# Kernel tuning notes

Measured on AMD Instinct MI355X. Metric: run time of the kernel, lower is better.

The kernel has to match this reference:

```python
"""Bidirectional hybrid encoder trunk: DEPTH layers of parallel head groups.

Each layer (sandwich RMSNorm around both sub-layers):
  h   = RMSNorm_pre(x)
  p   = h @ W_in   (one combined projection, columns partitioned among head groups)
  A: order-2 bidirectional Hyena on 256 channels (width-3 centred short conv, implicit
     FFN filters x exponential-decay window, FFT long convolutions, two gates)
  B: GQA, 8 query heads / 2 kv heads of 64, per-head q/k RMSNorm, 2-D axial rotary
  C: MLA, 4 heads, q rank 256, kv rank 128, nope 64 + decoupled shared rotary key 32, v 64
  y   = concat(RMSNorm(A), RMSNorm(B), RMSNorm(C)) @ W_out
  x  += RMSNorm_post(y)
  x  += RMSNorm_post(ConvGLU(RMSNorm_pre(x)))   gelu(dwconv3(h W_g)) * dwconv3(h W_u) -> W_down
Input x: (BATCH, SEQ, D_MODEL) float32. Output: (BATCH, SEQ, D_MODEL).
"""
import math
import jax, jax.numpy as jnp
from jax import lax
import numpy as np

D_MODEL = 1024
BATCH = 2
SEQ = 8192
DEPTH = 2

GRID_W = 64
Q_BLOCK = 128
NORM_EPS = 1e-6
ROPE_THETA = 10000.0

HY_D = 256
HY_ORDER = 2
HY_EMB = 33
HY_BANDS = (HY_EMB - 1) // 2
HY_FILTER_HIDDEN = 64
HY_DECAY_TARGET = 1e-2
HY_FAST_DECAY_PCT = 0.3
HY_SLOW_DECAY_PCT = 1.5

GQA_HEADS = 8
GQA_KV_HEADS = 2
GQA_HEAD_DIM = 64

MLA_HEADS = 4
MLA_Q_RANK = 256
MLA_KV_RANK = 128
MLA_NOPE_DIM = 64
MLA_ROPE_DIM = 32
MLA_V_DIM = 64

D_MIX = HY_D + GQA_HEADS * GQA_HEAD_DIM + MLA_HEADS * MLA_V_DIM

D_FF = 2816

IN_SPLITS = ((HY_ORDER + 1) * HY_D, GQA_HEADS * GQA_HEAD_DIM, GQA_KV_HEADS * GQA_HEAD_DIM,
             GQA_KV_HEADS * GQA_HEAD_DIM, MLA_Q_RANK, MLA_KV_RANK, MLA_ROPE_DIM)
D_IN = 1952


F32 = jnp.float32


def rms_norm(x, g):
    xf = x.astype(F32)
    y = xf * lax.rsqrt(jnp.mean(xf * xf, axis=-1, keepdims=True) + NORM_EPS)
    return (y * g.astype(F32)).astype(x.dtype)


def dwconv3(x, w, b):
    xp = jnp.pad(x, ((0, 0), (1, 1), (0, 0)))
    return xp[:, :-2] * w[0] + xp[:, 1:-1] * w[1] + xp[:, 2:] * w[2] + b


def axial_rope_tables(row_idx, col_idx, rot_dim):
    n_axis = rot_dim // 4
    inv = ROPE_THETA ** (-jnp.arange(n_axis, dtype=F32) / n_axis)
    ang = jnp.concatenate([row_idx[:, None].astype(F32) * inv,
                           col_idx[:, None].astype(F32) * inv], axis=-1)
    return jnp.cos(ang), jnp.sin(ang)


def apply_rope(x, cos, sin):
    x1, x2 = jnp.split(x.astype(F32), 2, axis=-1)
    return jnp.concatenate([x1 * cos - x2 * sin, x1 * sin + x2 * cos], axis=-1).astype(x.dtype)


def hyena_position_features(L):
    t = jnp.linspace(0.0, 1.0, L, dtype=F32)[:, None]
    w = 2.0 * math.pi * jnp.arange(L, dtype=F32)[:, None] / L
    f = jnp.linspace(1e-4, HY_BANDS - 1, HY_BANDS, dtype=F32)[None, :]
    z = jnp.concatenate([t, jnp.cos(f * w), -jnp.sin(f * w)], axis=-1)
    max_decay = math.log(HY_DECAY_TARGET) / HY_FAST_DECAY_PCT
    min_decay = math.log(HY_DECAY_TARGET) / HY_SLOW_DECAY_PCT
    deltas = jnp.linspace(min_decay, max_decay, HY_D, dtype=F32)
    window = jnp.exp(-t * jnp.abs(deltas)[None, :])
    return z, window


def hyena_filters(z, window, w1, b1, f1, w2, b2, f2, w3):
    h = jnp.sin(f1.astype(F32) * (z @ w1.astype(F32) + b1.astype(F32)))
    h = jnp.sin(f2.astype(F32) * (h @ w2.astype(F32) + b2.astype(F32)))
    h = (h @ w3.astype(F32)).reshape(-1, HY_ORDER, 2, HY_D)
    return h * window[:, None, None, :]


def bidir_fftconv(u, h_fwd, h_bwd, skip):
    L = u.shape[1]
    k = jnp.concatenate([h_fwd, h_bwd[::-1]], axis=0)
    uf = jnp.fft.rfft(u.astype(F32), n=2 * L, axis=1)
    kf = jnp.fft.rfft(k, axis=0)
    y = jnp.fft.irfft(uf * kf[None], n=2 * L, axis=1)[:, :L]
    return (y + u.astype(F32) * skip.astype(F32)).astype(u.dtype)


def hyena_mixer(u, conv_w, conv_b, filters, skip):
    uc = dwconv3(u, conv_w, conv_b)
    v, x1, x2 = jnp.split(uc, 3, axis=-1)
    z = v
    for i, gate in enumerate((x1, x2)):
        z = gate * bidir_fftconv(z, filters[:, i, 0], filters[:, i, 1], skip[i])
    return z


def gqa_attention(q, k, v, scale):
    B, L, Hq, d = q.shape
    Hkv = k.shape[2]
    G = Hq // Hkv
    nb = L // Q_BLOCK
    qb = q.reshape(B, nb, Q_BLOCK, Hkv, G, d).transpose(1, 0, 3, 4, 2, 5)

    def one_block(qi):
        s = jnp.einsum('bkgqd,bskd->bkgqs', qi, k, preferred_element_type=F32) * scale
        p = jax.nn.softmax(s, axis=-1).astype(v.dtype)
        return jnp.einsum('bkgqs,bskd->bkgqd', p, v)

    o = lax.map(one_block, qb)
    return o.transpose(1, 0, 4, 2, 3, 5).reshape(B, L, Hq * d)


def mla_attention(q_nope, q_pe, k_nope, k_pe, v, scale):
    B, L, H, dn = q_nope.shape
    dr = q_pe.shape[-1]
    dv = v.shape[-1]
    nb = L // Q_BLOCK
    qn = q_nope.reshape(B, nb, Q_BLOCK, H, dn).transpose(1, 0, 3, 2, 4)
    qr = q_pe.reshape(B, nb, Q_BLOCK, H, dr).transpose(1, 0, 3, 2, 4)

    def one_block(args):
        qn_i, qr_i = args
        s = (jnp.einsum('bhqd,bshd->bhqs', qn_i, k_nope, preferred_element_type=F32)
             + jnp.einsum('bhqr,bsr->bhqs', qr_i, k_pe, preferred_element_type=F32)) * scale
        p = jax.nn.softmax(s, axis=-1).astype(v.dtype)
        return jnp.einsum('bhqs,bshd->bhqd', p, v)

    o = lax.map(one_block, (qn, qr))
    return o.transpose(1, 0, 3, 2, 4).reshape(B, L, H * dv)


def setup_inputs(seed: int = 0) -> dict:
    key = jax.random.key(seed)
    ks = jax.random.split(key, 30)

    def nrm(k, shape, scale):
        return jax.random.normal(k, shape, F32) * scale

    def gain(k, n):
        return 1.0 + 0.05 * jax.random.normal(k, (DEPTH, n), F32)

    hy_cols = (HY_ORDER + 1) * HY_D
    return {
        'x': nrm(ks[0], (BATCH, SEQ, D_MODEL), 1.0),
        'mix_pre_norm': gain(ks[1], D_MODEL),
        'w_in': nrm(ks[2], (DEPTH, D_MODEL, D_IN), D_MODEL ** -0.5),
        'hy_conv_w': nrm(ks[3], (DEPTH, 3, hy_cols), 3 ** -0.5),
        'hy_conv_b': nrm(ks[4], (DEPTH, hy_cols), 0.01),
        'hy_filt_w1': nrm(ks[5], (DEPTH, HY_EMB, HY_FILTER_HIDDEN), HY_EMB ** -0.5),
        'hy_filt_b1': nrm(ks[6], (DEPTH, HY_FILTER_HIDDEN), 0.1),
        'hy_filt_freq1': gain(ks[7], HY_FILTER_HIDDEN),
        'hy_filt_w2': nrm(ks[8], (DEPTH, HY_FILTER_HIDDEN, HY_FILTER_HIDDEN), HY_FILTER_HIDDEN ** -0.5),
        'hy_filt_b2': nrm(ks[9], (DEPTH, HY_FILTER_HIDDEN), 0.1),
        'hy_filt_freq2': gain(ks[10], HY_FILTER_HIDDEN),
        'hy_filt_w3': nrm(ks[11], (DEPTH, HY_FILTER_HIDDEN, HY_ORDER * 2 * HY_D), HY_FILTER_HIDDEN ** -0.5),
        'hy_skip': nrm(ks[12], (DEPTH, HY_ORDER, HY_D), 0.5),
        'gqa_q_norm': gain(ks[13], GQA_HEAD_DIM),
        'gqa_k_norm': gain(ks[14], GQA_HEAD_DIM),
        'mla_q_a_norm': gain(ks[15], MLA_Q_RANK),
        'mla_w_uq': nrm(ks[16], (DEPTH, MLA_Q_RANK, MLA_HEADS * (MLA_NOPE_DIM + MLA_ROPE_DIM)), MLA_Q_RANK ** -0.5),
        'mla_kv_a_norm': gain(ks[17], MLA_KV_RANK),
        'mla_w_ukv': nrm(ks[18], (DEPTH, MLA_KV_RANK, MLA_HEADS * (MLA_NOPE_DIM + MLA_V_DIM)), MLA_KV_RANK ** -0.5),
        'hy_out_norm': gain(ks[19], HY_D),
        'gqa_out_norm': gain(ks[20], GQA_HEADS * GQA_HEAD_DIM),
        'mla_out_norm': gain(ks[21], MLA_HEADS * MLA_V_DIM),
        'w_out': nrm(ks[22], (DEPTH, D_MIX, D_MODEL), D_MIX ** -0.5),
        'mix_post_norm': gain(ks[23], D_MODEL),
        'ffn_pre_norm': gain(ks[24], D_MODEL),
        'w_up': nrm(ks[25], (DEPTH, D_MODEL, 2 * D_FF), D_MODEL ** -0.5),
        'ffn_conv_w': nrm(ks[26], (DEPTH, 3, 2 * D_FF), 3 ** -0.5),
        'ffn_conv_b': nrm(ks[27], (DEPTH, 2 * D_FF), 0.01),
        'w_down': nrm(ks[28], (DEPTH, D_FF, D_MODEL), D_FF ** -0.5),
        'ffn_post_norm': gain(ks[29], D_MODEL),
    }


def reference(x, mix_pre_norm, w_in, hy_conv_w, hy_conv_b, hy_filt_w1, hy_filt_b1, hy_filt_freq1,
              hy_filt_w2, hy_filt_b2, hy_filt_freq2, hy_filt_w3, hy_skip, gqa_q_norm, gqa_k_norm,
              mla_q_a_norm, mla_w_uq, mla_kv_a_norm, mla_w_ukv, hy_out_norm, gqa_out_norm,
              mla_out_norm, w_out, mix_post_norm, ffn_pre_norm, w_up, ffn_conv_w, ffn_conv_b,
              w_down, ffn_post_norm):
    B, L, _ = x.shape
    rows = L // GRID_W
    row_idx = jnp.broadcast_to(jnp.arange(rows)[:, None], (rows, GRID_W)).reshape(L)
    col_idx = jnp.broadcast_to(jnp.arange(GRID_W)[None, :], (rows, GRID_W)).reshape(L)

    cos_g, sin_g = axial_rope_tables(row_idx, col_idx, GQA_HEAD_DIM)
    cos_m, sin_m = axial_rope_tables(row_idx, col_idx, MLA_ROPE_DIM)
    z_pos, window = hyena_position_features(L)
    offsets = [int(o) for o in np.cumsum(IN_SPLITS)[:-1]]

    for l in range(DEPTH):
        h = rms_norm(x, mix_pre_norm[l])
        proj = h @ w_in[l]
        hy_in, gq, gk, gv, mq, mkv, mkr = jnp.split(proj, offsets, axis=-1)

        filters = hyena_filters(z_pos, window, hy_filt_w1[l], hy_filt_b1[l], hy_filt_freq1[l],
                                hy_filt_w2[l], hy_filt_b2[l], hy_filt_freq2[l], hy_filt_w3[l])
        y_hy = hyena_mixer(hy_in, hy_conv_w[l], hy_conv_b[l], filters, hy_skip[l])

        q = rms_norm(gq.reshape(B, L, GQA_HEADS, GQA_HEAD_DIM), gqa_q_norm[l])
        k = rms_norm(gk.reshape(B, L, GQA_KV_HEADS, GQA_HEAD_DIM), gqa_k_norm[l])
        q = apply_rope(q, cos_g[:, None, :], sin_g[:, None, :])
        k = apply_rope(k, cos_g[:, None, :], sin_g[:, None, :])
        v = gv.reshape(B, L, GQA_KV_HEADS, GQA_HEAD_DIM)
        y_gqa = gqa_attention(q, k, v, GQA_HEAD_DIM ** -0.5)

        cq = rms_norm(mq, mla_q_a_norm[l])
        qm = (cq @ mla_w_uq[l]).reshape(B, L, MLA_HEADS, MLA_NOPE_DIM + MLA_ROPE_DIM)
        q_nope, q_pe = jnp.split(qm, [MLA_NOPE_DIM], axis=-1)
        q_pe = apply_rope(q_pe, cos_m[:, None, :], sin_m[:, None, :])
        ckv = rms_norm(mkv, mla_kv_a_norm[l])
        kv = (ckv @ mla_w_ukv[l]).reshape(B, L, MLA_HEADS, MLA_NOPE_DIM + MLA_V_DIM)
        k_nope, v_m = jnp.split(kv, [MLA_NOPE_DIM], axis=-1)
        k_pe = apply_rope(mkr, cos_m, sin_m)
        y_mla = mla_attention(q_nope, q_pe, k_nope, k_pe, v_m,
                              (MLA_NOPE_DIM + MLA_ROPE_DIM) ** -0.5)

        groups = jnp.concatenate([rms_norm(y_hy, hy_out_norm[l]),
                                  rms_norm(y_gqa, gqa_out_norm[l]),
                                  rms_norm(y_mla, mla_out_norm[l])], axis=-1)
        x = x + rms_norm(groups @ w_out[l], mix_post_norm[l])

        h = rms_norm(x, ffn_pre_norm[l])
        up = dwconv3(h @ w_up[l], ffn_conv_w[l], ffn_conv_b[l])
        gate, val = jnp.split(up, 2, axis=-1)
        f = (jax.nn.gelu(gate, approximate=True) * val) @ w_down[l]
        x = x + rms_norm(f, ffn_post_norm[l])
    return x
```

## Files before the change

### kernel.hip

```cpp
#include <hip/hip_runtime.h>
#include <hip/hip_cooperative_groups.h>
#include <cstdio>
#include <cstdint>
namespace cg = cooperative_groups;

typedef unsigned short bf16_t;
typedef short bf16x8 __attribute__((ext_vector_type(8)));
typedef float f32x4 __attribute__((ext_vector_type(4)));
typedef float f32x16 __attribute__((ext_vector_type(16)));
typedef unsigned u32x2 __attribute__((ext_vector_type(2)));
typedef unsigned u32x4 __attribute__((ext_vector_type(4)));

#define DI __device__ __forceinline__
#ifndef REP_ATTN
#define REP_ATTN 1
#endif
#ifndef REP_HY
#define REP_HY 1
#endif
#ifndef REP_GEMM
#define REP_GEMM 1
#endif
#ifndef REP_PRO
#define REP_PRO 1
#endif
#ifndef REP_SYNC
#define REP_SYNC 1
#endif
#define XSYNC() do { _Pragma("unroll 1") for (int r_ = 0; r_ < REP_SYNC; ++r_) xcd_barrier(xb); } while (0)
#ifndef REP_EW
#define REP_EW 1
#endif
constexpr int L_ = 8192, T_ = 16384, NTHR = 512;
constexpr size_t MiB = 1u << 20;
constexpr size_t O_WIN = 0, O_WUQ = 8 * MiB, O_WUKV = 8 * MiB + 384 * 1024, O_RQ = 8 * MiB + 640 * 1024, O_RKV = 8 * MiB + 704 * 1024;
constexpr size_t O_BAR = 8 * MiB + 768 * 1024;
constexpr size_t O_WOUT = 9 * MiB, O_WUP = 13 * MiB, O_WDOWN = 35 * MiB, O_H2 = 46 * MiB;
constexpr size_t O_R1 = 50 * MiB;
constexpr size_t O_HYT = 114 * MiB;
constexpr size_t O_PROJB = 162 * MiB;
constexpr size_t O_HYOUT = 186 * MiB;
constexpr size_t O_QG = 199 * MiB, O_KG = 215 * MiB, O_VGT = 219 * MiB, O_QM = 223 * MiB, O_KM = 235 * MiB, O_VMT = 247 * MiB;
constexpr size_t O_XN = 223 * MiB;
constexpr size_t LDS_BYTES = 150 * 1024;

struct Params { const float* in[30]; float* out; unsigned char* ws; };

typedef __bf16 bf16v2_t __attribute__((ext_vector_type(2)));
typedef float f32v2_t __attribute__((ext_vector_type(2)));
DI bf16_t f2bf(float x) { const __bf16 b = (__bf16)x; return __builtin_bit_cast(bf16_t, b); }
DI float bf2f(bf16_t v) { return __uint_as_float(((unsigned)v) << 16); }
DI unsigned pack2(float lo, float hi) { const f32v2_t v = {lo, hi}; const bf16v2_t b = __builtin_convertvector(v, bf16v2_t); return __builtin_bit_cast(unsigned, b); }
DI float wave_sum(float v) {
#pragma unroll
    for (int o = 32; o >= 1; o >>= 1) v += __shfl_xor(v, o);
    return v;
}
DI int tid_fresh() { int t = threadIdx.x; asm volatile("" : "+v"(t)); return t; }
DI int perm16(int t) { return (t & ~15) | (t & 3) | (((t >> 3) & 1) << 2) | (((t >> 2) & 1) << 3); }

DI void convT(unsigned char* lds, const float* __restrict__ W, int K, int N, int Npad, const float* __restrict__ gain, bf16_t* __restrict__ dst, int mode) {
    float* tile = (float*)lds;
    const int tid = tid_fresh();
    const int nkt = K >> 6, nnt = Npad >> 6;
    for (int u = blockIdx.x; u < nkt * nnt; u += gridDim.x) {
        const int kt = u % nkt, ntile = u / nkt;
        const int k0 = kt * 64, n0 = ntile * 64;
        int src0 = n0;
        if (mode == 1) { const int jt = n0 >> 7, half = (n0 >> 6) & 1; src0 = half ? 2816 + 64 * jt : 64 * jt; }
        const bool valid = (mode == 1) || (n0 < N);
#pragma unroll
        for (int i = 0; i < 8; ++i) {
            const int kk = (tid >> 6) + 8 * i, nn = tid & 63;
// ... 128 lines not shown
        if (want_xn) {
            s2 = wave_sum(s2);
            const float r2 = rsqrtf(s2 * (1.0f / 1024.0f) + 1e-6f);
#pragma unroll
            for (int i = 0; i < 4; ++i) { u32x2 w; w.x = pack2(v[i][0] * r2, v[i][1] * r2); w.y = pack2(v[i][2] * r2, v[i][3] * r2); *(u32x2*)(xn + ro + i * 256 + lane * 4) = w; }
        }
    }
}

DI int swz128(int row, int chunk) { return row * 128 + ((chunk ^ ((row >> 1) & 7)) << 4); }

template <bool OVL, class Epi>
DI void gemm_phase(unsigned char* lds, const bf16_t* __restrict__ A, int lda, const bf16_t* __restrict__ Bt, int K, int nMt, int nNt, const Epi& epi) {
    typedef __attribute__((address_space(3))) unsigned char lds_uc;
    lds_uc* ldsl = (lds_uc*)lds;
    const int tid = tid_fresh(), lane = tid & 63, wid = tid >> 6, wm = wid & 3, wn = wid >> 2;
    const int r16 = lane & 15, q4 = lane >> 4;
    const int nk = K >> 6;
    const int xr = (r16 >> 1) & 7;
    const int ab0 = (64 * wm + r16) * 128 + ((q4 ^ xr) << 4), ab1 = (64 * wm + r16) * 128 + (((4 + q4) ^ xr) << 4);
    const int bb0 = 32768 + (64 * wn + r16) * 128 + ((q4 ^ xr) << 4), bb1 = 32768 + (64 * wn + r16) * 128 + (((4 + q4) ^ xr) << 4);
#pragma unroll 1
    for (int rep = 0; rep < REP_GEMM; ++rep)
    for (int u = blockIdx.x; u < nMt * nNt; u += gridDim.x) {
        const int um = u % nMt, un = u / nMt;
        const bf16_t* ap[4]; const bf16_t* bp[2];
        int t0 = 0, bb = 0;
        if (OVL) { bb = um / 33; t0 = 254 * (um % 33) - 1; }
#pragma unroll
        for (int i = 0; i < 4; ++i) {
            const int P = (wid * 4 + i) * 64 + lane, row = P >> 3, c = (P & 7) ^ ((row >> 1) & 7);
            int grow;
            if (OVL) { int t = t0 + row; t = t < 0 ? 0 : (t > L_ - 1 ? L_ - 1 : t); grow = bb * L_ + t; }
            else grow = um * 256 + row;
            ap[i] = A + (size_t)grow * lda + c * 8;
        }
#pragma unroll
        for (int i = 0; i < 2; ++i) {
            const int P = (wid * 2 + i) * 64 + lane, row = P >> 3, c = (P & 7) ^ ((row >> 1) & 7);
            bp[i] = Bt + (size_t)(un * 128 + row) * K + c * 8;
        }
        f32x4 acc[4][4];
#pragma unroll
        for (int a = 0; a < 4; ++a)
#pragma unroll
            for (int b = 0; b < 4; ++b) acc[a][b] = (f32x4){0.f, 0.f, 0.f, 0.f};
#define G_ISSUE(bufoff) do { _Pragma("unroll") for (int i = 0; i < 4; ++i) { __builtin_amdgcn_global_load_lds((const unsigned*)ap[i], (__attribute__((address_space(3))) unsigned*)(ldsl + (bufoff) + (wid * 4 + i) * 1024), 16, 0, 0); ap[i] += 64; } \
                             _Pragma("unroll") for (int i = 0; i < 2; ++i) { __builtin_amdgcn_global_load_lds((const unsigned*)bp[i], (__attribute__((address_space(3))) unsigned*)(ldsl + (bufoff) + 32768 + (wid * 2 + i) * 1024), 16, 0, 0); bp[i] += 64; } } while (0)
        __syncthreads();
        G_ISSUE(0);
        if (nk > 1) G_ISSUE(49152);
        int cb = 0, nb = 2 * 49152;
#pragma unroll 1
        for (int kt = 0; kt < nk; ++kt) {
            if (kt + 1 < nk) asm volatile("s_waitcnt vmcnt(6)" ::: "memory"); else asm volatile("s_waitcnt vmcnt(0)" ::: "memory");
            __builtin_amdgcn_s_barrier();
            asm volatile("" ::: "memory");
            if (kt + 2 < nk) G_ISSUE(nb);
            const unsigned char* lb = lds + cb;
            bf16x8 af0[4], bf0[4], af1[4], bf1[4];
            af0[0] = *(const bf16x8*)(lb + ab0);
#pragma unroll
            for (int nt = 0; nt < 4; ++nt) bf0[nt] = *(const bf16x8*)(lb + bb0 + nt * 2048);
#pragma unroll
            for (int mt = 1; mt < 4; ++mt) af0[mt] = *(const bf16x8*)(lb + ab0 + mt * 2048);
            af1[0] = *(const bf16x8*)(lb + ab1);
#pragma unroll
            for (int nt = 0; nt < 4; ++nt) bf1[nt] = *(const bf16x8*)(lb + bb1 + nt * 2048);
#pragma unroll
            for (int mt = 1; mt < 4; ++mt) af1[mt] = *(const bf16x8*)(lb + ab1 + mt * 2048);
            __builtin_amdgcn_sched_barrier(0);
#pragma unroll
            for (int mt = 0; mt < 4; ++mt)
#pragma unroll
                for (int nt = 0; nt < 4; ++nt) acc[mt][nt] = __builtin_amdgcn_mfma_f32_16x16x32_bf16(bf0[nt], af0[mt], acc[mt][nt], 0, 0, 0);
#pragma unroll
            for (int mt = 0; mt < 4; ++mt)
#pragma unroll
                for (int nt = 0; nt < 4; ++nt) acc[mt][nt] = __builtin_amdgcn_mfma_f32_16x16x32_bf16(bf1[nt], af1[mt], acc[mt][nt], 0, 0, 0);
            __builtin_amdgcn_sched_barrier(0);
            asm volatile("" ::: "memory");
            cb = (cb == 2 * 49152) ? 0 : cb + 49152;
            nb = (nb == 2 * 49152) ? 0 : nb + 49152;
        }
        if constexpr (Epi::STAGED) __syncthreads();
        int r16e = r16, q4e = q4;
        asm volatile("" : "+v"(r16e), "+v"(q4e));
        if constexpr (Epi::STAGED) {
            epi.staged(lds, acc, um, un, wm, wn, r16e, q4e);
        } else {
#pragma unroll
            for (int mt = 0; mt < 4; ++mt) { epi.row(um * 256 + 64 * wm + 16 * mt + r16e, un * 128 + 64 * wn, q4e, acc[mt]); asm volatile("" ::: "memory"); }
        }
    }
#undef G_ISSUE
}

struct EpiIn {
    static constexpr bool STAGED = true;
    float* hyT; bf16_t* projb;
    DI void staged(unsigned char* lds, const f32x4 (&acc)[4][4], int um, int un, int wm, int wn, int r16, int q4) const {
        if (un < 6) {
            float* st = (float*)lds + (wm + 4 * wn) * (64 * 65);
#pragma unroll
            for (int mt = 0; mt < 4; ++mt)
#pragma unroll
                for (int nt = 0; nt < 4; ++nt)
#pragma unroll
                    for (int i = 0; i < 4; ++i) st[(16 * nt + 4 * q4 + i) * 65 + 16 * mt + r16] = acc[mt][nt][i];
            asm volatile("s_waitcnt lgkmcnt(0)" ::: "memory");
            const int lane = r16 + 16 * q4;
            float* dst = hyT + (size_t)(un * 128 + 64 * wn) * T_ + um * 256 + 64 * wm + lane;
#pragma unroll 4
            for (int n = 0; n < 64; ++n) dst[(size_t)n * T_] = st[n * 65 + lane];
            __syncthreads();
        } else {
#pragma unroll
            for (int mt = 0; mt < 4; ++mt) {
                const int tok = um * 256 + 64 * wm + 16 * mt + r16;
#pragma unroll
                for (int nt = 0; nt < 4; ++nt) {
                    const int col = un * 128 + 64 * wn + 16 * nt + 4 * q4;
                    if (col < 1952) {
                        u32x2 w; w.x = pack2(acc[mt][nt][0], acc[mt][nt][1]); w.y = pack2(acc[mt][nt][2], acc[mt][nt][3]);
                        *(u32x2*)(projb + (unsigned)(tok * 1184 + (col - 768))) = w;
                    }
                }
            }
        }
    }
};
struct EpiF32 {
    static constexpr bool STAGED = false;
    float* C; int ldc;
    DI void row(int tok, int colbase, int q4, const f32x4 (&a)[4]) const {
#pragma unroll
        for (int nt = 0; nt < 4; ++nt) *(f32x4*)(C + (size_t)tok * ldc + colbase + 16 * nt + 4 * q4) = a[nt];
// ... 11 lines not shown
            if (col >= 384) continue;
            const int head = col / 96, j = col - head * 96;
            bf16_t* dst = Qm + ((size_t)(b * 4 + head) * L_ + t) * 96;
            if (j < 64) {
                u32x2 w; w.x = pack2(a[nt][0] * r, a[nt][1] * r); w.y = pack2(a[nt][2] * r, a[nt][3] * r);
                *(u32x2*)(dst + j) = w;
            } else if (j < 80) {
                if (nt < 3) {
                    const int p0 = j - 64;
                    float o1[4], o2[4];
#pragma unroll
                    for (int i = 0; i < 4; ++i) {
                        const int pp = p0 + i;
                        const float inv = __expf(-(float)(pp & 7) * (9.210340371976184f / 8.0f));
                        const float ang = (float)((pp < 8) ? (t >> 6) : (t & 63)) * inv;
                        float sn, cs; sincosf(ang, &sn, &cs);
                        const float x1 = a[nt][i] * r, x2 = a[(nt < 3) ? nt + 1 : 3][i] * r;
                        o1[i] = x1 * cs - x2 * sn; o2[i] = x1 * sn + x2 * cs;
                    }
                    u32x2 w; w.x = pack2(o1[0], o1[1]); w.y = pack2(o1[2], o1[3]);
                    *(u32x2*)(dst + j) = w;
                    w.x = pack2(o2[0], o2[1]); w.y = pack2(o2[2], o2[3]);
                    *(u32x2*)(dst + j + 16) = w;
                }
            }
        }
    }
};
struct EpiUkv {
    static constexpr bool STAGED = false;
    bf16_t* Km; bf16_t* VmT; const float* rkv;
// ... 11 lines not shown
#pragma unroll
                for (int i = 0; i < 4; ++i) VmT[((size_t)(b * 4 + head) * 64 + (j - 64 + i)) * L_ + perm16(t)] = f2bf(a[nt][i] * r);
            }
        }
    }
};
DI float gelu_tanh(float x) {
    const float u = 0.7978845608028654f * (x + 0.044715f * x * x * x);
    const float e = __expf(2.0f * u);
    const float th = 1.0f - 2.0f / (e + 1.0f);
    return 0.5f * x * (1.0f + th);
}
struct EpiUp {
    static constexpr bool STAGED = true;
    bf16_t* act; const float* cw; const float* cb;
    DI void staged(unsigned char* lds, const f32x4 (&acc)[4][4], int um, int un, int wm, int wn, int r16, int q4) const {
        float* st = (float*)lds;
#pragma unroll
        for (int mt = 0; mt < 4; ++mt)
#pragma unroll
            for (int nt = 0; nt < 4; ++nt) *(f32x4*)(st + (64 * wm + 16 * mt + r16) * 132 + 64 * wn + 16 * nt + 4 * q4) = acc[mt][nt];
        __syncthreads();
        const int tid = tid_fresh(), j = tid & 63, seg = tid >> 6;
        const int ch = 64 * un + j;
        const float g0 = cw[ch], g1 = cw[5632 + ch], g2 = cw[2 * 5632 + ch], gb = cb[ch];
        const float v0 = cw[2816 + ch], v1 = cw[5632 + 2816 + ch], v2 = cw[2 * 5632 + 2816 + ch], vb = cb[2816 + ch];
        const int bb = um / 33, t0 = 254 * (um % 33) - 1;
        const int r0 = 32 * seg;
#define UPV(rr, cc) ((((rr) >= 0) && ((rr) <= 255) && (t0 + (rr) >= 0) && (t0 + (rr) < L_)) ? st[(rr) * 132 + (cc)] : 0.f)
        float gp = UPV(r0 - 1, j), vp = UPV(r0 - 1, 64 + j);
        float gc = UPV(r0, j), vc = UPV(r0, 64 + j);
#pragma unroll 4
        for (int i = 0; i < 32; ++i) {
            const int r = r0 + i;
            const float gn = UPV(r + 1, j), vn = UPV(r + 1, 64 + j);
            const int t = t0 + r;
            if (r >= 1 && r <= 254 && t < L_) {
                const float cg = g0 * gp + g1 * gc + g2 * gn + gb;
                const float cv = v0 * vp + v1 * vc + v2 * vn + vb;
                act[(size_t)(bb * L_ + t) * 2816 + ch] = f2bf(gelu_tanh(cg) * cv);
            }
            gp = gc; gc = gn; vp = vc; vc = vn;
        }
#undef UPV
        __syncthreads();
    }
};

DI void prep_phase(const Params& p, int l) {
    const int tid_ = tid_fresh(); const int lane = tid_ & 63, wid = tid_ >> 6;
    const bf16_t* projb = (const bf16_t*)(p.ws + O_PROJB);
    bf16_t* Qg = (bf16_t*)(p.ws + O_QG); bf16_t* Kg = (bf16_t*)(p.ws + O_KG); bf16_t* VgT = (bf16_t*)(p.ws + O_VGT);
    bf16_t* Km = (bf16_t*)(p.ws + O_KM);
    float* rq = (float*)(p.ws + O_RQ); float* rkv = (float*)(p.ws + O_RKV);
    const float* gq = p.in[13] + l * 64; const float* gk = p.in[14] + l * 64;
    const int hd = lane >> 3, sub = lane & 7;
    float gq1[4], gq2[4], gk1[4], gk2[4];
#pragma unroll
    for (int i = 0; i < 4; ++i) { gq1[i] = gq[4 * sub + i]; gq2[i] = gq[32 + 4 * sub + i]; gk1[i] = gk[4 * sub + i]; gk2[i] = gk[32 + 4 * sub + i]; }
    const float qscale = 0.125f * 1.4426950408889634f;
    for (int tok = blockIdx.x * 8 + wid; tok < T_; tok += gridDim.x * 8) {
        const int b = tok >> 13, t = tok & (L_ - 1);
        const bf16_t* pr = projb + (size_t)tok * 1184;
        float cs[4], sn[4];
#pragma unroll
        for (int i = 0; i < 4; ++i) {
            const int pp = 4 * sub + i;
            const float inv = __expf(-(float)(pp & 15) * (9.210340371976184f / 16.0f));
            const float ang = (float)((pp < 16) ? (t >> 6) : (t & 63)) * inv;
            sincosf(ang, &sn[i], &cs[i]);
        }
        {
            const u32x2 w1 = *(const u32x2*)(pr + hd * 64 + 4 * sub), w2 = *(const u32x2*)(pr + hd * 64 + 32 + 4 * sub);
            float x1[4] = {bf2f((bf16_t)(w1.x & 0xffff)), bf2f((bf16_t)(w1.x >> 16)), bf2f((bf16_t)(w1.y & 0xffff)), bf2f((bf16_t)(w1.y >> 16))};
            float x2[4] = {bf2f((bf16_t)(w2.x & 0xffff)), bf2f((bf16_t)(w2.x >> 16)), bf2f((bf16_t)(w2.y & 0xffff)), bf2f((bf16_t)(w2.y >> 16))};
            float ss = 0.f;
#pragma unroll
            for (int i = 0; i < 4; ++i) ss += x1[i] * x1[i] + x2[i] * x2[i];
            ss += __shfl_xor(ss, 1); ss += __shfl_xor(ss, 2); ss += __shfl_xor(ss, 4);
            const float r = rsqrtf(ss * (1.0f / 64.0f) + 1e-6f);
            float o1[4], o2[4];
#pragma unroll
            for (int i = 0; i < 4; ++i) { const float a = x1[i] * r * gq1[i], c = x2[i] * r * gq2[i]; o1[i] = (a * cs[i] - c * sn[i]) * qscale; o2[i] = (a * sn[i] + c * cs[i]) * qscale; }
            bf16_t* dst = Qg + ((size_t)(b * 8 + hd) * L_ + t) * 64;
            u32x2 w; w.x = pack2(o1[0], o1[1]); w.y = pack2(o1[2], o1[3]); *(u32x2*)(dst + 4 * sub) = w;
// ... 25 lines not shown
            const u32x2 w = *(const u32x2*)(pr + 768 + 4 * lane);
            const float a0 = bf2f((bf16_t)(w.x & 0xffff)), a1 = bf2f((bf16_t)(w.x >> 16)), a2 = bf2f((bf16_t)(w.y & 0xffff)), a3 = bf2f((bf16_t)(w.y >> 16));
            float ss = wave_sum(a0 * a0 + a1 * a1 + a2 * a2 + a3 * a3);
            if (lane == 0) rq[tok] = rsqrtf(ss * (1.0f / 256.0f) + 1e-6f);
        }
        {
            const unsigned w = *(const unsigned*)(pr + 1024 + 2 * lane);
            const float a0 = bf2f((bf16_t)(w & 0xffff)), a1 = bf2f((bf16_t)(w >> 16));
            float ss = wave_sum(a0 * a0 + a1 * a1);
            if (lane == 0) rkv[tok] = rsqrtf(ss * (1.0f / 128.0f) + 1e-6f);
        }
        if (lane < 16) {
            const float x1 = bf2f(pr[1152 + lane]), x2 = bf2f(pr[1152 + 16 + lane]);
            const float inv = __expf(-(float)(lane & 7) * (9.210340371976184f / 8.0f));
            const float ang = (float)((lane < 8) ? (t >> 6) : (t & 63)) * inv;
            float s1, c1; sincosf(ang, &s1, &c1);
            const bf16_t o1 = f2bf(x1 * c1 - x2 * s1), o2 = f2bf(x1 * s1 + x2 * c1);
#pragma unroll
            for (int hh = 0; hh < 4; ++hh) { bf16_t* dst = Km + ((size_t)(b * 4 + hh) * L_ + t) * 96 + 64; dst[lane] = o1; dst[16 + lane] = o2; }
        }
    }
}

template <int DQK> DI int kswz(int row, int chunk) {
    if (DQK == 64) return row * 128 + ((chunk ^ ((row >> 1) & 7)) << 4);
    else return row * 192 + ((chunk ^ ((row >> 2) & 3)) << 4);
}
template <int DQK>
DI void attn_unit(unsigned char* lds, const bf16_t* __restrict__ Qp, const bf16_t* __restrict__ Kp, const bf16_t* __restrict__ VTp, bf16_t* __restrict__ Yp  ) {
    constexpr int NS = DQK / 16, NC = DQK / 8, KB = 64 * DQK * 2, KVB = KB + 8192;
    const int tid = tid_fresh(), lane = tid & 63, w = tid >> 6, r = lane & 31, h = lane >> 5;
// ... 410 lines not shown

extern __shared__ __attribute__((aligned(16))) unsigned char smem[];

__global__ void __launch_bounds__(512) fwd_megakernel(Params p) {
    cg::grid_group grid = cg::this_grid();
    unsigned char* lds = smem;
    unsigned char* ws = p.ws;
    unsigned* bar = (unsigned*)(ws + O_BAR);
    volatile LAS unsigned* xb_st = (volatile LAS unsigned*)(smem + LDS_BYTES - 16);
    if (threadIdx.x < 4) xb_st[threadIdx.x] = 0u;
    if (blockIdx.x == 0) for (int i = threadIdx.x; i < XCD_BAR_WORDS; i += NTHR) bar[i] = 0u;
    __syncthreads();
#pragma unroll 1
    for (int l2 = 0; l2 < 2 * REP_PRO; ++l2) { const int l = l2 & 1;
        convT(lds, p.in[2] + (size_t)l * 1024 * 1952, 1024, 1952, 2048, p.in[1] + l * 1024, (bf16_t*)(ws + O_WIN) + (size_t)l * 2048 * 1024, 0);
        convT(lds, p.in[16] + (size_t)l * 256 * 384, 256, 384, 384, p.in[15] + l * 256, (bf16_t*)(ws + O_WUQ) + (size_t)l * 384 * 256, 0);
        convT(lds, p.in[18] + (size_t)l * 128 * 512, 128, 512, 512, p.in[17] + l * 128, (bf16_t*)(ws + O_WUKV) + (size_t)l * 512 * 128, 0);
        convT(lds, p.in[25] + (size_t)l * 1024 * 5632, 1024, 5632, 5632, p.in[24] + l * 1024, (bf16_t*)(ws + O_WUP) + (size_t)l * 5632 * 1024, 1);
        convT(lds, p.in[28] + (size_t)l * 2816 * 1024, 2816, 1024, 1024, nullptr, (bf16_t*)(ws + O_WDOWN) + (size_t)l * 1024 * 2816, 0);
    }
    {
        float* tile = (float*)lds;
        const int tid = tid_fresh();
        for (int u = blockIdx.x; u < 2 * 16 * 16; u += gridDim.x) {
            const int l = u >> 8, kt = (u & 255) & 15, ntile = (u & 255) >> 4;
            const int k0 = kt * 64, n0 = ntile * 64;
            const float* W = p.in[22] + (size_t)l * 1024 * 1024;
            bf16_t* dst = (bf16_t*)(ws + O_WOUT) + (size_t)l * 1024 * 1024;
#pragma unroll
            for (int i = 0; i < 8; ++i) {
                const int kk = (tid >> 6) + 8 * i, nn = tid & 63, k = k0 + kk;
// ... 11 lines not shown
                *(u32x4*)(dst + (size_t)(n0 + nn) * 1024 + k0 + kb) = w;
            }
            __syncthreads();
        }
    }
    hy_h2_phase(lds, p);
    rownorm_phase(p.in[0], (bf16_t*)(ws + O_XN));
    grid.sync();
    const XcdBarrier xb = xcd_barrier_post(bar, xb_st);


#pragma unroll 1
    for (int l = 0; l < 2; ++l) {
        {
            EpiIn e; e.hyT = (float*)(ws + O_HYT); e.projb = (bf16_t*)(ws + O_PROJB);
            gemm_phase<false>(lds, (const bf16_t*)(ws + O_XN), 1024, (const bf16_t*)(ws + O_WIN) + (size_t)l * 2048 * 1024, 1024, 64, 16, e);
        }
        XSYNC();
#pragma unroll 1
        for (int rep = 0; rep < REP_EW; ++rep) prep_phase(p, l);
        ft_phase(lds, p, l);
        XSYNC();
        {
            EpiUq e; e.Qm = (bf16_t*)(ws + O_QM); e.rq = (const float*)(ws + O_RQ); e.sc = 0.10206207261596577f * 1.4426950408889634f;
            gemm_phase<false>(lds, (const bf16_t*)(ws + O_PROJB) + 768, 1184, (const bf16_t*)(ws + O_WUQ) + (size_t)l * 384 * 256, 256, 64, 3, e);
            EpiUkv e2; e2.Km = (bf16_t*)(ws + O_KM); e2.VmT = (bf16_t*)(ws + O_VMT); e2.rkv = (const float*)(ws + O_RKV);
            gemm_phase<false>(lds, (const bf16_t*)(ws + O_PROJB) + 1024, 1184, (const bf16_t*)(ws + O_WUKV) + (size_t)l * 512 * 128, 128, 64, 4, e2);
        }
        XSYNC();
#pragma unroll 1
        for (int rep = 0; rep < REP_HY; ++rep)
        for (int c = blockIdx.x; c < 256; c += gridDim.x) hyena_unit(lds, p, l, c);
#pragma unroll 1
        for (int rep = 0; rep < REP_ATTN; ++rep)
        for (int u = blockIdx.x; u < 512; u += gridDim.x) {
            const int qt = u & 31, hh = (u >> 5) & 7, b = u >> 8, hk = hh >> 2;
            attn_unit<64>(lds, (const bf16_t*)(ws + O_QG) + ((size_t)(b * 8 + hh) * L_ + qt * 256) * 64,
                          (const bf16_t*)(ws + O_KG) + (size_t)(b * 2 + hk) * L_ * 64,
                          (const bf16_t*)(ws + O_VGT) + (size_t)(b * 2 + hk) * 64 * L_,
                          (bf16_t*)(ws + O_PROJB) + (size_t)(b * L_ + qt * 256) * 768 + hh * 64);
        }
#pragma unroll 1
        for (int rep = 0; rep < REP_ATTN; ++rep)
        for (int u = blockIdx.x; u < 256; u += gridDim.x) {
            const int qt = u & 31, hh = (u >> 5) & 3, b = u >> 7;
            attn_unit<96>(lds, (const bf16_t*)(ws + O_QM) + ((size_t)(b * 4 + hh) * L_ + qt * 256) * 96,
                          (const bf16_t*)(ws + O_KM) + (size_t)(b * 4 + hh) * L_ * 96,
                          (const bf16_t*)(ws + O_VMT) + (size_t)(b * 4 + hh) * 64 * L_,
                          (bf16_t*)(ws + O_PROJB) + (size_t)(b * L_ + qt * 256) * 768 + 512 + hh * 64);
        }
        XSYNC();
#pragma unroll 1
        for (int rep = 0; rep < REP_EW; ++rep) groups_phase(lds, p);
        XSYNC();
        {
            EpiF32 e; e.C = (float*)(ws + O_R1); e.ldc = 1024;
            gemm_phase<false>(lds, (const bf16_t*)(ws + O_HYT), 1024, (const bf16_t*)(ws + O_WOUT) + (size_t)l * 1024 * 1024, 1024, 64, 8, e);
        }
        XSYNC();
        resid_phase((const float*)(ws + O_R1), l == 0 ? p.in[0] : p.out, p.in[23] + l * 1024, p.out, (bf16_t*)(ws + O_XN), true);
        XSYNC();
        {
            EpiUp e; e.act = (bf16_t*)(ws + O_HYT); e.cw = p.in[26] + (size_t)l * 3 * 5632; e.cb = p.in[27] + (size_t)l * 5632;
            gemm_phase<true>(lds, (const bf16_t*)(ws + O_XN), 1024, (const bf16_t*)(ws + O_WUP) + (size_t)l * 5632 * 1024, 1024, 66, 44, e);
        }
        XSYNC();
        {
            EpiF32 e; e.C = (float*)(ws + O_R1); e.ldc = 1024;
            gemm_phase<false>(lds, (const bf16_t*)(ws + O_HYT), 2816, (const bf16_t*)(ws + O_WDOWN) + (size_t)l * 1024 * 2816, 2816, 64, 8, e);
        }
        XSYNC();
        resid_phase((const float*)(ws + O_R1), p.out, p.in[29] + l * 1024, p.out, (bf16_t*)(ws + O_XN), l == 0);
        if (l == 0) XSYNC();
    }
}

extern "C" void kernel_launch(void* const* d_in, const int* in_sizes, int n_in,
                              void* d_out, int out_size, void* d_ws, size_t ws_size,
                              hipStream_t stream) {
    static int grid_blocks = 0;
    if (!grid_blocks) {
        int dev = 0, cus = 0, per_cu = 0;
        (void)hipGetDevice(&dev);
        (void)hipDeviceGetAttribute(&cus, hipDeviceAttributeMultiprocessorCount, dev);
// ... 14 lines not shown
```

Baseline: 3.234 ms.

## Enlarge GEMM tiles to 256x256 with double-buffered LDS and fast sincos

Switches the shared GEMM from 256x128 tiles with triple-buffered 64-deep K stages to 256x256 tiles with two 64 KiB stages. Each wave now owns 128x64 outputs with 8x4 accumulators. Every epilogue (input projection, MLA up-projection, ConvGLU up) is reworked to match, and weight padding and offsets grow for the wider N tiles. Rotary sincosf calls are also replaced by hardware sin/cos on range-reduced revolutions. The larger tiles raise operand reuse and cut B-matrix traffic, but they double accumulator registers, give less prefetch depth, leave fewer tiles to balance across CUs, and lower sincos accuracy.

```diff
diff --git a/kernel.hip b/kernel.hip
--- a/kernel.hip
+++ b/kernel.hip
@@ -33,8 +33,8 @@
 #endif
 constexpr int L_ = 8192, T_ = 16384, NTHR = 512;
 constexpr size_t MiB = 1u << 20;
-constexpr size_t O_WIN = 0, O_WUQ = 8 * MiB, O_WUKV = 8 * MiB + 384 * 1024, O_RQ = 8 * MiB + 640 * 1024, O_RKV = 8 * MiB + 704 * 1024;
-constexpr size_t O_BAR = 8 * MiB + 768 * 1024;
+constexpr size_t O_WIN = 0, O_WUQ = 8 * MiB, O_WUKV = 8 * MiB + 512 * 1024, O_RQ = 8 * MiB + 768 * 1024, O_RKV = 8 * MiB + 832 * 1024;
+constexpr size_t O_BAR = 8 * MiB + 896 * 1024;
 constexpr size_t O_WOUT = 9 * MiB, O_WUP = 13 * MiB, O_WDOWN = 35 * MiB, O_H2 = 46 * MiB;
 constexpr size_t O_R1 = 50 * MiB;
 constexpr size_t O_HYT = 114 * MiB;
@@ -57,6 +57,10 @@
     return v;
 }
 DI int tid_fresh() { int t = threadIdx.x; asm volatile("" : "+v"(t)); return t; }
+DI void fast_sincos(float ang, float* s, float* c) {
+    float rev = ang * 0.15915494309189535f; rev -= rintf(rev);
+    *s = __builtin_amdgcn_sinf(rev); *c = __builtin_amdgcn_cosf(rev);
+}
 DI int perm16(int t) { return (t & ~15) | (t & 3) | (((t >> 3) & 1) << 2) | (((t >> 2) & 1) << 3); }
 
 DI void convT(unsigned char* lds, const float* __restrict__ W, int K, int N, int Npad, const float* __restrict__ gain, bf16_t* __restrict__ dst, int mode) {
@@ -215,17 +219,17 @@
 DI void gemm_phase(unsigned char* lds, const bf16_t* __restrict__ A, int lda, const bf16_t* __restrict__ Bt, int K, int nMt, int nNt, const Epi& epi) {
     typedef __attribute__((address_space(3))) unsigned char lds_uc;
     lds_uc* ldsl = (lds_uc*)lds;
-    const int tid = tid_fresh(), lane = tid & 63, wid = tid >> 6, wm = wid & 3, wn = wid >> 2;
+    const int tid = tid_fresh(), lane = tid & 63, wid = tid >> 6, wm = wid & 1, wn = wid >> 1;
     const int r16 = lane & 15, q4 = lane >> 4;
     const int nk = K >> 6;
     const int xr = (r16 >> 1) & 7;
-    const int ab0 = (64 * wm + r16) * 128 + ((q4 ^ xr) << 4), ab1 = (64 * wm + r16) * 128 + (((4 + q4) ^ xr) << 4);
+    const int ab0 = (128 * wm + r16) * 128 + ((q4 ^ xr) << 4), ab1 = (128 * wm + r16) * 128 + (((4 + q4) ^ xr) << 4);
     const int bb0 = 32768 + (64 * wn + r16) * 128 + ((q4 ^ xr) << 4), bb1 = 32768 + (64 * wn + r16) * 128 + (((4 + q4) ^ xr) << 4);
 #pragma unroll 1
     for (int rep = 0; rep < REP_GEMM; ++rep)
     for (int u = blockIdx.x; u < nMt * nNt; u += gridDim.x) {
         const int um = u % nMt, un = u / nMt;
-        const bf16_t* ap[4]; const bf16_t* bp[2];
+        const bf16_t* ap[4]; const bf16_t* bp[4];
         int t0 = 0, bb = 0;
         if (OVL) { bb = um / 33; t0 = 254 * (um % 33) - 1; }
 #pragma unroll
@@ -235,63 +239,50 @@
             if (OVL) { int t = t0 + row; t = t < 0 ? 0 : (t > L_ - 1 ? L_ - 1 : t); grow = bb * L_ + t; }
             else grow = um * 256 + row;
             ap[i] = A + (size_t)grow * lda + c * 8;
-        }
-#pragma unroll
-        for (int i = 0; i < 2; ++i) {
-            const int P = (wid * 2 + i) * 64 + lane, row = P >> 3, c = (P & 7) ^ ((row >> 1) & 7);
-            bp[i] = Bt + (size_t)(un * 128 + row) * K + c * 8;
-        }
-        f32x4 acc[4][4];
-#pragma unroll
-        for (int a = 0; a < 4; ++a)
+            bp[i] = Bt + (size_t)(un * 256 + row) * K + c * 8;
+        }
+        f32x4 acc[8][4];
+#pragma unroll
+        for (int a = 0; a < 8; ++a)
 #pragma unroll
             for (int b = 0; b < 4; ++b) acc[a][b] = (f32x4){0.f, 0.f, 0.f, 0.f};
 #define G_ISSUE(bufoff) do { _Pragma("unroll") for (int i = 0; i < 4; ++i) { __builtin_amdgcn_global_load_lds((const unsigned*)ap[i], (__attribute__((address_space(3))) unsigned*)(ldsl + (bufoff) + (wid * 4 + i) * 1024), 16, 0, 0); ap[i] += 64; } \
-                             _Pragma("unroll") for (int i = 0; i < 2; ++i) { __builtin_amdgcn_global_load_lds((const unsigned*)bp[i], (__attribute__((address_space(3))) unsigned*)(ldsl + (bufoff) + 32768 + (wid * 2 + i) * 1024), 16, 0, 0); bp[i] += 64; } } while (0)
+                             _Pragma("unroll") for (int i = 0; i < 4; ++i) { __builtin_amdgcn_global_load_lds((const unsigned*)bp[i], (__attribute__((address_space(3))) unsigned*)(ldsl + (bufoff) + 32768 + (wid * 4 + i) * 1024), 16, 0, 0); bp[i] += 64; } } while (0)
         __syncthreads();
         G_ISSUE(0);
-        if (nk > 1) G_ISSUE(49152);
-        int cb = 0, nb = 2 * 49152;
+        asm volatile("s_waitcnt vmcnt(0)" ::: "memory");
+        __builtin_amdgcn_s_barrier();
+        asm volatile("" ::: "memory");
 #pragma unroll 1
         for (int kt = 0; kt < nk; ++kt) {
-            if (kt + 1 < nk) asm volatile("s_waitcnt vmcnt(6)" ::: "memory"); else asm volatile("s_waitcnt vmcnt(0)" ::: "memory");
+            const int cb = (kt & 1) * 65536;
+            if (kt + 1 < nk) G_ISSUE(65536 - cb);
+            const unsigned char* lb = lds + cb;
+#pragma unroll
+            for (int ks = 0; ks < 2; ++ks) {
+                bf16x8 af[8], bfr[4];
+#pragma unroll
+                for (int nt = 0; nt < 4; ++nt) bfr[nt] = *(const bf16x8*)(lb + (ks ? bb1 : bb0) + nt * 2048);
+#pragma unroll
+                for (int mt = 0; mt < 8; ++mt) af[mt] = *(const bf16x8*)(lb + (ks ? ab1 : ab0) + mt * 2048);
+                __builtin_amdgcn_sched_barrier(0);
+#pragma unroll
+                for (int mt = 0; mt < 8; ++mt)
+#pragma unroll
+                    for (int nt = 0; nt < 4; ++nt) acc[mt][nt] = __builtin_amdgcn_mfma_f32_16x16x32_bf16(bfr[nt], af[mt], acc[mt][nt], 0, 0, 0);
+                __builtin_amdgcn_sched_barrier(0);
+            }
+            asm volatile("s_waitcnt vmcnt(0) lgkmcnt(0)" ::: "memory");
             __builtin_amdgcn_s_barrier();
             asm volatile("" ::: "memory");
-            if (kt + 2 < nk) G_ISSUE(nb);
-            const unsigned char* lb = lds + cb;
-            bf16x8 af0[4], bf0[4], af1[4], bf1[4];
-            af0[0] = *(const bf16x8*)(lb + ab0);
-#pragma unroll
-            for (int nt = 0; nt < 4; ++nt) bf0[nt] = *(const bf16x8*)(lb + bb0 + nt * 2048);
-#pragma unroll
-            for (int mt = 1; mt < 4; ++mt) af0[mt] = *(const bf16x8*)(lb + ab0 + mt * 2048);
-            af1[0] = *(const bf16x8*)(lb + ab1);
-#pragma unroll
-            for (int nt = 0; nt < 4; ++nt) bf1[nt] = *(const bf16x8*)(lb + bb1 + nt * 2048);
-#pragma unroll
-            for (int mt = 1; mt < 4; ++mt) af1[mt] = *(const bf16x8*)(lb + ab1 + mt * 2048);
-            __builtin_amdgcn_sched_barrier(0);
-#pragma unroll
-            for (int mt = 0; mt < 4; ++mt)
-#pragma unroll
-                for (int nt = 0; nt < 4; ++nt) acc[mt][nt] = __builtin_amdgcn_mfma_f32_16x16x32_bf16(bf0[nt], af0[mt], acc[mt][nt], 0, 0, 0);
-#pragma unroll
-            for (int mt = 0; mt < 4; ++mt)
-#pragma unroll
-                for (int nt = 0; nt < 4; ++nt) acc[mt][nt] = __builtin_amdgcn_mfma_f32_16x16x32_bf16(bf1[nt], af1[mt], acc[mt][nt], 0, 0, 0);
-            __builtin_amdgcn_sched_barrier(0);
-            asm volatile("" ::: "memory");
-            cb = (cb == 2 * 49152) ? 0 : cb + 49152;
-            nb = (nb == 2 * 49152) ? 0 : nb + 49152;
-        }
-        if constexpr (Epi::STAGED) __syncthreads();
+        }
         int r16e = r16, q4e = q4;
         asm volatile("" : "+v"(r16e), "+v"(q4e));
         if constexpr (Epi::STAGED) {
             epi.staged(lds, acc, um, un, wm, wn, r16e, q4e);
         } else {
 #pragma unroll
-            for (int mt = 0; mt < 4; ++mt) { epi.row(um * 256 + 64 * wm + 16 * mt + r16e, un * 128 + 64 * wn, q4e, acc[mt]); asm volatile("" ::: "memory"); }
+            for (int mt = 0; mt < 8; ++mt) { epi.row(um * 256 + 128 * wm + 16 * mt + r16e, un * 256 + 64 * wn, q4e, acc[mt]); asm volatile("" ::: "memory"); }
         }
     }
 #undef G_ISSUE
@@ -300,28 +291,32 @@
 struct EpiIn {
     static constexpr bool STAGED = true;
     float* hyT; bf16_t* projb;
-    DI void staged(unsigned char* lds, const f32x4 (&acc)[4][4], int um, int un, int wm, int wn, int r16, int q4) const {
-        if (un < 6) {
-            float* st = (float*)lds + (wm + 4 * wn) * (64 * 65);
-#pragma unroll
-            for (int mt = 0; mt < 4; ++mt)
-#pragma unroll
-                for (int nt = 0; nt < 4; ++nt)
-#pragma unroll
-                    for (int i = 0; i < 4; ++i) st[(16 * nt + 4 * q4 + i) * 65 + 16 * mt + r16] = acc[mt][nt][i];
-            asm volatile("s_waitcnt lgkmcnt(0)" ::: "memory");
+    template <int HF> static DI void hy_half(float* st, const f32x4 (&acc)[8][4], float* dst, int r16, int q4, int lane) {
+#pragma unroll
+        for (int mt = 0; mt < 4; ++mt)
+#pragma unroll
+            for (int nt = 0; nt < 4; ++nt)
+#pragma unroll
+                for (int i = 0; i < 4; ++i) st[(16 * nt + 4 * q4 + i) * 65 + 16 * mt + r16] = acc[4 * HF + mt][nt][i];
+        asm volatile("s_waitcnt lgkmcnt(0)" ::: "memory");
+#pragma unroll 4
+        for (int n = 0; n < 64; ++n) dst[(size_t)n * T_] = st[n * 65 + lane];
+        asm volatile("s_waitcnt lgkmcnt(0)" ::: "memory");
+    }
+    DI void staged(unsigned char* lds, const f32x4 (&acc)[8][4], int um, int un, int wm, int wn, int r16, int q4) const {
+        if (un < 3) {
+            float* st = (float*)lds + (wm + 2 * wn) * (64 * 65);
             const int lane = r16 + 16 * q4;
-            float* dst = hyT + (size_t)(un * 128 + 64 * wn) * T_ + um * 256 + 64 * wm + lane;
-#pragma unroll 4
-            for (int n = 0; n < 64; ++n) dst[(size_t)n * T_] = st[n * 65 + lane];
-            __syncthreads();
+            float* dst = hyT + (size_t)(un * 256 + 64 * wn) * T_ + um * 256 + 128 * wm + lane;
+            hy_half<0>(st, acc, dst, r16, q4, lane);
+            hy_half<1>(st, acc, dst + 64, r16, q4, lane);
         } else {
 #pragma unroll
-            for (int mt = 0; mt < 4; ++mt) {
-                const int tok = um * 256 + 64 * wm + 16 * mt + r16;
+            for (int mt = 0; mt < 8; ++mt) {
+                const int tok = um * 256 + 128 * wm + 16 * mt + r16;
 #pragma unroll
                 for (int nt = 0; nt < 4; ++nt) {
-                    const int col = un * 128 + 64 * wn + 16 * nt + 4 * q4;
+                    const int col = un * 256 + 64 * wn + 16 * nt + 4 * q4;
                     if (col < 1952) {
                         u32x2 w; w.x = pack2(acc[mt][nt][0], acc[mt][nt][1]); w.y = pack2(acc[mt][nt][2], acc[mt][nt][3]);
                         *(u32x2*)(projb + (unsigned)(tok * 1184 + (col - 768))) = w;
@@ -363,7 +358,7 @@
                         const int pp = p0 + i;
                         const float inv = __expf(-(float)(pp & 7) * (9.210340371976184f / 8.0f));
                         const float ang = (float)((pp < 8) ? (t >> 6) : (t & 63)) * inv;
-                        float sn, cs; sincosf(ang, &sn, &cs);
+                        float sn, cs; fast_sincos(ang, &sn, &cs);
                         const float x1 = a[nt][i] * r, x2 = a[(nt < 3) ? nt + 1 : 3][i] * r;
                         o1[i] = x1 * cs - x2 * sn; o2[i] = x1 * sn + x2 * cs;
                     }
@@ -405,36 +400,41 @@
 struct EpiUp {
     static constexpr bool STAGED = true;
     bf16_t* act; const float* cw; const float* cb;
-    DI void staged(unsigned char* lds, const f32x4 (&acc)[4][4], int um, int un, int wm, int wn, int r16, int q4) const {
+    DI void staged(unsigned char* lds, const f32x4 (&acc)[8][4], int um, int un, int wm, int wn, int r16, int q4) const {
         float* st = (float*)lds;
-#pragma unroll
-        for (int mt = 0; mt < 4; ++mt)
-#pragma unroll
-            for (int nt = 0; nt < 4; ++nt) *(f32x4*)(st + (64 * wm + 16 * mt + r16) * 132 + 64 * wn + 16 * nt + 4 * q4) = acc[mt][nt];
-        __syncthreads();
-        const int tid = tid_fresh(), j = tid & 63, seg = tid >> 6;
-        const int ch = 64 * un + j;
-        const float g0 = cw[ch], g1 = cw[5632 + ch], g2 = cw[2 * 5632 + ch], gb = cb[ch];
-        const float v0 = cw[2816 + ch], v1 = cw[5632 + 2816 + ch], v2 = cw[2 * 5632 + 2816 + ch], vb = cb[2816 + ch];
+        const int tid = threadIdx.x, j = tid & 63, seg = tid >> 6;
         const int bb = um / 33, t0 = 254 * (um % 33) - 1;
         const int r0 = 32 * seg;
+#pragma unroll 1
+        for (int hf = 0; hf < 2; ++hf) {
+            if ((wn >> 1) == hf) {
+#pragma unroll
+                for (int mt = 0; mt < 8; ++mt)
+#pragma unroll
+                    for (int nt = 0; nt < 4; ++nt) *(f32x4*)(st + (128 * wm + 16 * mt + r16) * 132 + 64 * (wn & 1) + 16 * nt + 4 * q4) = acc[mt][nt];
+            }
+            __syncthreads();
+            const int ch = 64 * (2 * un + hf) + j;
+            const float g0 = cw[ch], g1 = cw[5632 + ch], g2 = cw[2 * 5632 + ch], gb = cb[ch];
+            const float v0 = cw[2816 + ch], v1 = cw[5632 + 2816 + ch], v2 = cw[2 * 5632 + 2816 + ch], vb = cb[2816 + ch];
 #define UPV(rr, cc) ((((rr) >= 0) && ((rr) <= 255) && (t0 + (rr) >= 0) && (t0 + (rr) < L_)) ? st[(rr) * 132 + (cc)] : 0.f)
-        float gp = UPV(r0 - 1, j), vp = UPV(r0 - 1, 64 + j);
-        float gc = UPV(r0, j), vc = UPV(r0, 64 + j);
+            float gp = UPV(r0 - 1, j), vp = UPV(r0 - 1, 64 + j);
+            float gc = UPV(r0, j), vc = UPV(r0, 64 + j);
 #pragma unroll 4
-        for (int i = 0; i < 32; ++i) {
-            const int r = r0 + i;
-            const float gn = UPV(r + 1, j), vn = UPV(r + 1, 64 + j);
-            const int t = t0 + r;
-            if (r >= 1 && r <= 254 && t < L_) {
-                const float cg = g0 * gp + g1 * gc + g2 * gn + gb;
-                const float cv = v0 * vp + v1 * vc + v2 * vn + vb;
-                act[(size_t)(bb * L_ + t) * 2816 + ch] = f2bf(gelu_tanh(cg) * cv);
-            }
-            gp = gc; gc = gn; vp = vc; vc = vn;
-        }
+            for (int i = 0; i < 32; ++i) {
+                const int r = r0 + i;
+                const float gn = UPV(r + 1, j), vn = UPV(r + 1, 64 + j);
+                const int t = t0 + r;
+                if (r >= 1 && r <= 254 && t < L_) {
+                    const float cg = g0 * gp + g1 * gc + g2 * gn + gb;
+                    const float cv = v0 * vp + v1 * vc + v2 * vn + vb;
+                    act[(size_t)(bb * L_ + t) * 2816 + ch] = f2bf(gelu_tanh(cg) * cv);
+                }
+                gp = gc; gc = gn; vp = vc; vc = vn;
+            }
 #undef UPV
-        __syncthreads();
+            __syncthreads();
+        }
     }
 };
 
@@ -459,7 +459,7 @@
             const int pp = 4 * sub + i;
             const float inv = __expf(-(float)(pp & 15) * (9.210340371976184f / 16.0f));
             const float ang = (float)((pp < 16) ? (t >> 6) : (t & 63)) * inv;
-            sincosf(ang, &sn[i], &cs[i]);
+            fast_sincos(ang, &sn[i], &cs[i]);
         }
         {
             const u32x2 w1 = *(const u32x2*)(pr + hd * 64 + 4 * sub), w2 = *(const u32x2*)(pr + hd * 64 + 32 + 4 * sub);
@@ -515,7 +515,7 @@
             const float x1 = bf2f(pr[1152 + lane]), x2 = bf2f(pr[1152 + 16 + lane]);
             const float inv = __expf(-(float)(lane & 7) * (9.210340371976184f / 8.0f));
             const float ang = (float)((lane < 8) ? (t >> 6) : (t & 63)) * inv;
-            float s1, c1; sincosf(ang, &s1, &c1);
+            float s1, c1; fast_sincos(ang, &s1, &c1);
             const bf16_t o1 = f2bf(x1 * c1 - x2 * s1), o2 = f2bf(x1 * s1 + x2 * c1);
 #pragma unroll
             for (int hh = 0; hh < 4; ++hh) { bf16_t* dst = Km + ((size_t)(b * 4 + hh) * L_ + t) * 96 + 64; dst[lane] = o1; dst[16 + lane] = o2; }
@@ -956,7 +956,7 @@
 #pragma unroll 1
     for (int l2 = 0; l2 < 2 * REP_PRO; ++l2) { const int l = l2 & 1;
         convT(lds, p.in[2] + (size_t)l * 1024 * 1952, 1024, 1952, 2048, p.in[1] + l * 1024, (bf16_t*)(ws + O_WIN) + (size_t)l * 2048 * 1024, 0);
-        convT(lds, p.in[16] + (size_t)l * 256 * 384, 256, 384, 384, p.in[15] + l * 256, (bf16_t*)(ws + O_WUQ) + (size_t)l * 384 * 256, 0);
+        convT(lds, p.in[16] + (size_t)l * 256 * 384, 256, 384, 512, p.in[15] + l * 256, (bf16_t*)(ws + O_WUQ) + (size_t)l * 512 * 256, 0);
         convT(lds, p.in[18] + (size_t)l * 128 * 512, 128, 512, 512, p.in[17] + l * 128, (bf16_t*)(ws + O_WUKV) + (size_t)l * 512 * 128, 0);
         convT(lds, p.in[25] + (size_t)l * 1024 * 5632, 1024, 5632, 5632, p.in[24] + l * 1024, (bf16_t*)(ws + O_WUP) + (size_t)l * 5632 * 1024, 1);
         convT(lds, p.in[28] + (size_t)l * 2816 * 1024, 2816, 1024, 1024, nullptr, (bf16_t*)(ws + O_WDOWN) + (size_t)l * 1024 * 2816, 0);
@@ -998,7 +998,7 @@
     for (int l = 0; l < 2; ++l) {
         {
             EpiIn e; e.hyT = (float*)(ws + O_HYT); e.projb = (bf16_t*)(ws + O_PROJB);
-            gemm_phase<false>(lds, (const bf16_t*)(ws + O_XN), 1024, (const bf16_t*)(ws + O_WIN) + (size_t)l * 2048 * 1024, 1024, 64, 16, e);
+            gemm_phase<false>(lds, (const bf16_t*)(ws + O_XN), 1024, (const bf16_t*)(ws + O_WIN) + (size_t)l * 2048 * 1024, 1024, 64, 8, e);
         }
         XSYNC();
 #pragma unroll 1
@@ -1007,9 +1007,9 @@
         XSYNC();
         {
             EpiUq e; e.Qm = (bf16_t*)(ws + O_QM); e.rq = (const float*)(ws + O_RQ); e.sc = 0.10206207261596577f * 1.4426950408889634f;
-            gemm_phase<false>(lds, (const bf16_t*)(ws + O_PROJB) + 768, 1184, (const bf16_t*)(ws + O_WUQ) + (size_t)l * 384 * 256, 256, 64, 3, e);
+            gemm_phase<false>(lds, (const bf16_t*)(ws + O_PROJB) + 768, 1184, (const bf16_t*)(ws + O_WUQ) + (size_t)l * 512 * 256, 256, 64, 2, e);
             EpiUkv e2; e2.Km = (bf16_t*)(ws + O_KM); e2.VmT = (bf16_t*)(ws + O_VMT); e2.rkv = (const float*)(ws + O_RKV);
-            gemm_phase<false>(lds, (const bf16_t*)(ws + O_PROJB) + 1024, 1184, (const bf16_t*)(ws + O_WUKV) + (size_t)l * 512 * 128, 128, 64, 4, e2);
+            gemm_phase<false>(lds, (const bf16_t*)(ws + O_PROJB) + 1024, 1184, (const bf16_t*)(ws + O_WUKV) + (size_t)l * 512 * 128, 128, 64, 2, e2);
         }
         XSYNC();
 #pragma unroll 1
@@ -1039,19 +1039,19 @@
         XSYNC();
         {
             EpiF32 e; e.C = (float*)(ws + O_R1); e.ldc = 1024;
-            gemm_phase<false>(lds, (const bf16_t*)(ws + O_HYT), 1024, (const bf16_t*)(ws + O_WOUT) + (size_t)l * 1024 * 1024, 1024, 64, 8, e);
+            gemm_phase<false>(lds, (const bf16_t*)(ws + O_HYT), 1024, (const bf16_t*)(ws + O_WOUT) + (size_t)l * 1024 * 1024, 1024, 64, 4, e);
         }
         XSYNC();
         resid_phase((const float*)(ws + O_R1), l == 0 ? p.in[0] : p.out, p.in[23] + l * 1024, p.out, (bf16_t*)(ws + O_XN), true);
         XSYNC();
         {
             EpiUp e; e.act = (bf16_t*)(ws + O_HYT); e.cw = p.in[26] + (size_t)l * 3 * 5632; e.cb = p.in[27] + (size_t)l * 5632;
-            gemm_phase<true>(lds, (const bf16_t*)(ws + O_XN), 1024, (const bf16_t*)(ws + O_WUP) + (size_t)l * 5632 * 1024, 1024, 66, 44, e);
+            gemm_phase<true>(lds, (const bf16_t*)(ws + O_XN), 1024, (const bf16_t*)(ws + O_WUP) + (size_t)l * 5632 * 1024, 1024, 66, 22, e);
         }
         XSYNC();
         {
             EpiF32 e; e.C = (float*)(ws + O_R1); e.ldc = 1024;
-            gemm_phase<false>(lds, (const bf16_t*)(ws + O_HYT), 2816, (const bf16_t*)(ws + O_WDOWN) + (size_t)l * 1024 * 2816, 2816, 64, 8, e);
+            gemm_phase<false>(lds, (const bf16_t*)(ws + O_HYT), 2816, (const bf16_t*)(ws + O_WDOWN) + (size_t)l * 1024 * 2816, 2816, 64, 4, e);
         }
         XSYNC();
         resid_phase((const float*)(ws + O_R1), p.out, p.in[29] + l * 1024, p.out, (bf16_t*)(ws + O_XN), l == 0);
```

Result: faster. 3.083 ms (-4.7%).
